# Kernel tuning notes

Hardware: AMD Instinct MI355X
Metric: run time of the kernel (lower is better)

The kernel has to match this reference:

```python
"""Hybrid bidirectional encoder trunk (2 layers), conditioned by adaLN, applied to two request groups with shared weights.

Inputs:
  x_prompt (BATCH, SEQ, D_MODEL), x_sample (DEC_BATCH, DEC_SEQ, D_MODEL)
  c_prompt (BATCH, D_MODEL), c_sample (DEC_BATCH, D_MODEL)   per-sequence conditioning vectors
  weights (shared by both groups)
Outputs: (y_prompt (BATCH, SEQ, D_MODEL), y_sample (DEC_BATCH, DEC_SEQ, D_MODEL))

Layer l even: [short gated conv (A) || Conformer conv module (B)] -> SwiGLU FFN
Layer l odd : [chunked spatial-gating MLP (C) || Fourier mixing (D)] -> SwiGLU FFN
Each sub-layer: x = x + gate * f(RMSNorm(x) * (1 + scale) + shift), (shift, scale, gate) from c.
"""
import jax, jax.numpy as jnp
from jax import lax

D_MODEL = 1024
BATCH = 8
SEQ = 8192
DEPTH = 2
DEC_BATCH = 2
DEC_SEQ = 16384

N_EVEN = (DEPTH + 1) // 2
N_ODD = DEPTH // 2
D_A = 512
D_B = 512
K_A = 3
K_B = 31
D_C = 768
H_C = 6
DH_C = D_C // H_C
CHUNK = 128
D_D = 256
G_D = 4
DG_D = D_D // G_D
D_FF = ((8 * D_MODEL // 3 + 255) // 256) * 256
N_MOD = 6
EPS = 1e-6


def rmsnorm(x, g):
    x32 = x.astype(jnp.float32)
    y = x32 * lax.rsqrt(jnp.mean(x32 * x32, axis=-1, keepdims=True) + EPS)
    return y.astype(x.dtype) * g


def layernorm(x, g, b):
    x32 = x.astype(jnp.float32)
    mu = jnp.mean(x32, axis=-1, keepdims=True)
    var = jnp.mean(jnp.square(x32 - mu), axis=-1, keepdims=True)
    y = (x32 - mu) * lax.rsqrt(var + EPS)
    return y.astype(x.dtype) * g + b


def depthwise_conv(x, w):
    k, ch = w.shape
    return lax.conv_general_dilated(
        x, w[:, None, :].astype(x.dtype), window_strides=(1,), padding=[(k // 2, k // 2)],
        dimension_numbers=("NWC", "WIO", "NWC"), feature_group_count=ch)


def mixer_ab(h, w_in, conv_a, conv_b_w, conv_b_b, ln_g, ln_b, w_out):
    p = h @ w_in
    a_b, a_c, a_x, b_val, b_gate = jnp.split(
        p, [D_A, 2 * D_A, 3 * D_A, 3 * D_A + D_B], axis=-1)
    y_a = a_b * depthwise_conv(a_c * a_x, conv_a)
    g = b_val * jax.nn.sigmoid(b_gate)
    z = depthwise_conv(g, conv_b_w) + conv_b_b
    y_b = jax.nn.silu(layernorm(z, ln_g, ln_b))
    return jnp.concatenate([y_a, y_b], axis=-1) @ w_out


def mixer_cd(h, w_in, ln_g, ln_b, w_s, b_s, w_out):
    bsz, s, _ = h.shape
    p = h @ w_in
    u, v, f = jnp.split(p, [D_C, 2 * D_C], axis=-1)
    v = layernorm(v, ln_g, ln_b)
    vc = v.reshape(bsz, s // CHUNK, CHUNK, H_C, DH_C)
    sv = jnp.einsum('hpq,bnqhd->bnphd', w_s, vc) + b_s.T[None, None, :, :, None]
    y_c = u * sv.reshape(bsz, s, D_C)
    fg = f.reshape(bsz, s, G_D, DG_D).astype(jnp.float32)
    y_d = jnp.fft.fftn(fg, axes=(1, 3), norm="ortho").real.astype(h.dtype).reshape(bsz, s, D_D)
    return jnp.concatenate([y_c, y_d], axis=-1) @ w_out


def swiglu(h, w_in, w_out):
    gate, up = jnp.split(h @ w_in, 2, axis=-1)
    return (jax.nn.silu(gate) * up) @ w_out


def trunk(x, c, ada_w, ada_b, mix_norm_g, ffn_norm_g,
          ab_w_in, ab_conv_a, ab_conv_b_w, ab_conv_b_b, ab_ln_g, ab_ln_b, ab_w_out,
          cd_w_in, cd_ln_g, cd_ln_b, cd_w_s, cd_b_s, cd_w_out,
          ffn_w_in, ffn_w_out, final_g):
    sc = jax.nn.silu(c)
    for l in range(DEPTH):
        mod = (sc @ ada_w[l] + ada_b[l])[:, None, :]
        sh1, sc1, g1, sh2, sc2, g2 = jnp.split(mod, N_MOD, axis=-1)
        h = rmsnorm(x, mix_norm_g[l]) * (1 + sc1) + sh1
        if l % 2 == 0:
            i = l // 2
            m = mixer_ab(h, ab_w_in[i], ab_conv_a[i], ab_conv_b_w[i], ab_conv_b_b[i],
                         ab_ln_g[i], ab_ln_b[i], ab_w_out[i])
        else:
            i = l // 2
            m = mixer_cd(h, cd_w_in[i], cd_ln_g[i], cd_ln_b[i], cd_w_s[i], cd_b_s[i], cd_w_out[i])
        x = x + g1 * m
        h = rmsnorm(x, ffn_norm_g[l]) * (1 + sc2) + sh2
        x = x + g2 * swiglu(h, ffn_w_in[l], ffn_w_out[l])
    return rmsnorm(x, final_g)


def setup_inputs(seed: int = 0) -> dict:
    key = jax.random.key(seed)
    ks = jax.random.split(key, 32)
    f32 = jnp.float32
    D = D_MODEL

    def nrm(k, shape, scale):
        return jax.random.normal(k, shape, f32) * scale

    return {
        "x_prompt": nrm(ks[0], (BATCH, SEQ, D), 1.0),
        "x_sample": nrm(ks[1], (DEC_BATCH, DEC_SEQ, D), 1.0),
        "c_prompt": nrm(ks[2], (BATCH, D), 1.0),
        "c_sample": nrm(ks[3], (DEC_BATCH, D), 1.0),
        "ada_w": nrm(ks[4], (DEPTH, D, N_MOD * D), D ** -0.5),
        "ada_b": nrm(ks[5], (DEPTH, N_MOD * D), 0.02),
        "mix_norm_g": 1.0 + nrm(ks[6], (DEPTH, D), 0.02),
        "ffn_norm_g": 1.0 + nrm(ks[7], (DEPTH, D), 0.02),
        "ab_w_in": nrm(ks[8], (N_EVEN, D, 3 * D_A + 2 * D_B), D ** -0.5),
        "ab_conv_a": nrm(ks[9], (N_EVEN, K_A, D_A), K_A ** -0.5),
        "ab_conv_b_w": nrm(ks[10], (N_EVEN, K_B, D_B), K_B ** -0.5),
        "ab_conv_b_b": nrm(ks[11], (N_EVEN, D_B), 0.02),
        "ab_ln_g": 1.0 + nrm(ks[12], (N_EVEN, D_B), 0.02),
        "ab_ln_b": nrm(ks[13], (N_EVEN, D_B), 0.02),
        "ab_w_out": nrm(ks[14], (N_EVEN, D_A + D_B, D), (D_A + D_B) ** -0.5),
        "cd_w_in": nrm(ks[15], (N_ODD, D, 2 * D_C + D_D), D ** -0.5),
        "cd_ln_g": 1.0 + nrm(ks[16], (N_ODD, D_C), 0.02),
        "cd_ln_b": nrm(ks[17], (N_ODD, D_C), 0.02),
        "cd_w_s": nrm(ks[18], (N_ODD, H_C, CHUNK, CHUNK), CHUNK ** -0.5),
        "cd_b_s": nrm(ks[19], (N_ODD, H_C, CHUNK), 0.02),
        "cd_w_out": nrm(ks[20], (N_ODD, D_C + D_D, D), (D_C + D_D) ** -0.5),
        "ffn_w_in": nrm(ks[21], (DEPTH, D, 2 * D_FF), D ** -0.5),
        "ffn_w_out": nrm(ks[22], (DEPTH, D_FF, D), D_FF ** -0.5),
        "final_g": 1.0 + nrm(ks[23], (D,), 0.02),
    }


def reference(x_prompt, x_sample, c_prompt, c_sample, ada_w, ada_b, mix_norm_g, ffn_norm_g,
              ab_w_in, ab_conv_a, ab_conv_b_w, ab_conv_b_b, ab_ln_g, ab_ln_b, ab_w_out,
              cd_w_in, cd_ln_g, cd_ln_b, cd_w_s, cd_b_s, cd_w_out,
              ffn_w_in, ffn_w_out, final_g):
    y_prompt = trunk(x_prompt, c_prompt, ada_w, ada_b, mix_norm_g, ffn_norm_g,
                     ab_w_in, ab_conv_a, ab_conv_b_w, ab_conv_b_b, ab_ln_g, ab_ln_b, ab_w_out,
                     cd_w_in, cd_ln_g, cd_ln_b, cd_w_s, cd_b_s, cd_w_out,
                     ffn_w_in, ffn_w_out, final_g)
    y_sample = trunk(x_sample, c_sample, ada_w, ada_b, mix_norm_g, ffn_norm_g,
                     ab_w_in, ab_conv_a, ab_conv_b_w, ab_conv_b_b, ab_ln_g, ab_ln_b, ab_w_out,
                     cd_w_in, cd_ln_g, cd_ln_b, cd_w_s, cd_b_s, cd_w_out,
                     ffn_w_in, ffn_w_out, final_g)
    return (y_prompt, y_sample)
```

## Files before the change

kernel.hip:

```cpp
#include <hip/hip_runtime.h>
#include <hip/hip_cooperative_groups.h>
#include <cstdio>
namespace cg = cooperative_groups;

namespace pg8 {
#define PG8_LAS __attribute__((address_space(3)))
typedef unsigned short bf16_t;
typedef short bf16x8 __attribute__((ext_vector_type(8)));
typedef float f32x4 __attribute__((ext_vector_type(4)));
typedef unsigned u32x4 __attribute__((ext_vector_type(4)));
constexpr int BM = 256, BK = 64, HALF = 128, HTB = HALF * BK * 2  , STAGE_BYTES = 8 * HTB, NXCD = 8, WGM = 8;

__host__ __device__ __forceinline__ int lds_byte(int r, int c) { const int st = (r >> 4) * 2 + (c >> 5), rr = r & 15, cc = c & 31, ob = rr * 64 + cc * 2; return st * 1024 + (ob ^ (((ob >> 9) & 1) << 5)); }
__host__ __device__ __forceinline__ void stage_rc(int b, int& R, int& C) { const int st = b / 1024, sb = b % 1024, swz = sb ^ (((sb >> 9) & 1) << 5); R = (st >> 1) * 16 + swz / 64; C = (st & 1) * 32 + (swz % 64) / 2; }
__host__ __device__ __forceinline__ int perm32(int rho) { const int n = rho >> 4, i = rho & 15; return 8 * (i >> 2) + 4 * n + (i & 3); }

struct Unit { int pm, pn; };
struct Gemm { const bf16_t* A; const bf16_t* Bt; int M, N, K; size_t bseq; };
__device__ __forceinline__ int seq_of_pm(int pm) { return pm < 256 ? (pm >> 5) : 8 + ((pm - 256) >> 6); }

struct StaticOrder {
    int nM, nN, nwg, G, c;
    __host__ __device__ void init(int M, int N, int G_, int c_) { nM = M / BM; nN = N / BM; nwg = nM * nN; G = G_; c = c_; }
    __host__ __device__ bool next(int i, Unit& u) const {
        const long L = (long)i * G + c; if (L >= nwg) return false;
        int wgid = (int)L; { const int q = nwg / NXCD, r = nwg % NXCD, xcd = wgid % NXCD, off = wgid / NXCD; wgid = (xcd < r ? xcd * (q + 1) : r * (q + 1) + (xcd - r) * q) + off; }
        const int nig = WGM * nN, gid = wgid / nig, fm = gid * WGM, gsz = (nM - fm) < WGM ? (nM - fm) : WGM;
        u.pm = fm + ((wgid % nig) % gsz); u.pn = (wgid % nig) / gsz; return true;
    }
    __device__ __forceinline__ void a_ready(const Unit&) const {}
    __device__ __forceinline__ void done(const Unit&) const {}
};
__device__ __forceinline__ unsigned cvt_pk_bf16(float lo, float hi) { unsigned r; asm volatile("v_cvt_pk_bf16_f32 %0, %1, %2" : "=v"(r) : "v"(lo), "v"(hi)); return r; }
template <class Epi, class Sched>
__device__ __forceinline__ void gemm_phase(PG8_LAS unsigned char* lds, const Gemm g, const Sched& S, const Epi& E) {
    int tid = threadIdx.x; asm volatile("" : "+v"(tid)); const int wid = __builtin_amdgcn_readfirstlane(tid >> 6), lane = tid & 63, wr = wid >> 2, wc = wid & 3, fr = lane & 15, fq = lane >> 4;
    const int K = g.K, nt = K / BK;
    unsigned voffA[2], voffB[2];
#pragma unroll
    for (int i = 0; i < 2; ++i) { int R, C; stage_rc(tid * 16 + i * 8192, R, C); const int Rb = Epi::PERM ? ((R & ~31) + perm32(R & 31)) : R;
        voffA[i] = (unsigned)(R * K + C) * 2u; voffB[i] = (unsigned)(Rb * K + C) * 2u; }
    const size_t kstep = (size_t)(BK * 2);
    const size_t hstep = (size_t)HALF * K * 2;
    const size_t tstep = 2 * hstep;
    const unsigned ldsw = (unsigned)wid * 1024u;
    const int aoff = lds_byte(wr * 64 + fr, fq * 8), boff = lds_byte(wc * 32 + fr, fq * 8);
#define PG8_SA(b, h) (((b) * 2 + (h)) * HTB)
#define PG8_SB(b, h) ((4 + (b) * 2 + (h)) * HTB)
#define PG8_STAGE(bufoff, gbase, voff) do { _Pragma("unroll") for (int _i = 0; _i < 2; ++_i) \
        __builtin_amdgcn_global_load_lds((const unsigned*)((const char*)(gbase) + (voff)[_i]), (PG8_LAS unsigned*)(lds + (bufoff) + ldsw + _i * 8192), 16, 0, 0); } while (0)
#define PG8_LDA(dst, b, h) do { _Pragma("unroll") for (int m = 0; m < 4; ++m) _Pragma("unroll") for (int k = 0; k < 2; ++k) dst[m][k] = *(const PG8_LAS bf16x8*)(lds + PG8_SA(b, h) + aoff + m * 2048 + k * 1024); } while (0)
#define PG8_LDB(dst, b, h) do { _Pragma("unroll") for (int n = 0; n < 2; ++n) _Pragma("unroll") for (int k = 0; k < 2; ++k) dst[n][k] = *(const PG8_LAS bf16x8*)(lds + PG8_SB(b, h) + boff + n * 2048 + k * 1024); } while (0)
#define PG8_MMA(ai, bj, At, Bt) do { __builtin_amdgcn_s_setprio(1); _Pragma("unroll") for (int m = 0; m < 4; ++m) _Pragma("unroll") for (int n = 0; n < 2; ++n) _Pragma("unroll") for (int k = 0; k < 2; ++k) \
        acc[ai][bj][m][n] = __builtin_amdgcn_mfma_f32_16x16x32_bf16(Bt[n][k], At[m][k], acc[ai][bj][m][n], 0, 0, 0); __builtin_amdgcn_s_setprio(0); } while (0)
#define PG8_WAIT_V(n) asm volatile("s_waitcnt vmcnt(" #n ")" ::: "memory")
#define PG8_WAIT_L(n) asm volatile("s_waitcnt lgkmcnt(" #n ")" ::: "memory")
#define PG8_BAR __builtin_amdgcn_s_barrier()
#define PG8_SCHED __builtin_amdgcn_sched_barrier(0)
    Unit cur, nxt; int ui = 0;
    if (!S.next(0, cur)) return;
    f32x4 acc[2][2][4][2];
#pragma unroll
    for (int a = 0; a < 2; ++a)
#pragma unroll
        for (int b = 0; b < 2; ++b)
#pragma unroll
            for (int m = 0; m < 4; ++m)
#pragma unroll
                for (int n = 0; n < 2; ++n) acc[a][b][m][n] = (f32x4){0.f, 0.f, 0.f, 0.f};
    bf16x8 At[4][2], B0[2][2], B1[2][2];
    const char* cA = (const char*)g.A + (size_t)cur.pm * tstep; const char* cB = (const char*)g.Bt + (size_t)cur.pn * tstep + (size_t)seq_of_pm(cur.pm) * g.bseq;
    S.a_ready(cur);
    PG8_STAGE(PG8_SB(0, 0), cB, voffB); PG8_STAGE(PG8_SA(0, 0), cA, voffA); PG8_STAGE(PG8_SB(0, 1), cB + hstep, voffB); PG8_STAGE(PG8_SA(0, 1), cA + hstep, voffA);
    if (wr == 1) PG8_BAR;
    PG8_WAIT_V(4); PG8_BAR;
    PG8_STAGE(PG8_SB(1, 0), cB + kstep, voffB); PG8_STAGE(PG8_SA(1, 0), cA + kstep, voffA); PG8_STAGE(PG8_SB(1, 1), cB + hstep + kstep, voffB);
    PG8_WAIT_V(6); PG8_BAR;
    for (;;) {
        const bool has_next = S.next(ui + 1, nxt);
        const char* nA = has_next ? (const char*)g.A + (size_t)nxt.pm * tstep : cA; const char* nB = has_next ? (const char*)g.Bt + (size_t)nxt.pn * tstep + (size_t)seq_of_pm(nxt.pm) * g.bseq : cB;
        for (int t = 0; t < nt; t += 2) {
            const bool last = (t == nt - 2);
            const char* a1 = cA + (size_t)(t + 1) * kstep;
            const char* a2 = last ? nA : cA + (size_t)(t + 2) * kstep; const char* b2 = last ? nB : cB + (size_t)(t + 2) * kstep;
            const char* a3 = a2 + kstep; const char* b3 = b2 + kstep;
            if (last && has_next) S.a_ready(nxt);
            PG8_LDB(B0, 0, 0); PG8_SCHED; PG8_LDA(At, 0, 0); PG8_STAGE(PG8_SA(1, 1), a1 + hstep, voffA);
            PG8_WAIT_L(8); PG8_BAR; PG8_WAIT_L(0); PG8_MMA(0, 0, At, B0); PG8_BAR; PG8_SCHED;
            PG8_LDB(B1, 0, 1); PG8_STAGE(PG8_SB(0, 0), b2, voffB);
            PG8_BAR; PG8_WAIT_L(0); PG8_MMA(0, 1, At, B1); PG8_BAR;
            PG8_LDA(At, 0, 1); PG8_STAGE(PG8_SA(0, 0), a2, voffA);
            PG8_BAR; PG8_WAIT_L(0); PG8_MMA(1, 0, At, B0); PG8_BAR; PG8_SCHED;
            PG8_STAGE(PG8_SB(0, 1), b2 + hstep, voffB);
            PG8_WAIT_V(6); PG8_BAR; PG8_MMA(1, 1, At, B1); PG8_BAR;
            PG8_LDB(B0, 1, 0); PG8_SCHED; PG8_LDA(At, 1, 0); PG8_STAGE(PG8_SA(0, 1), a2 + hstep, voffA);
            PG8_WAIT_L(8); PG8_BAR; PG8_WAIT_L(0); PG8_MMA(0, 0, At, B0); PG8_BAR; PG8_SCHED;
            PG8_LDB(B1, 1, 1); PG8_STAGE(PG8_SB(1, 0), b3, voffB);
            PG8_BAR; PG8_WAIT_L(0); PG8_MMA(0, 1, At, B1); PG8_BAR;
            PG8_LDA(At, 1, 1); PG8_STAGE(PG8_SA(1, 0), a3, voffA);
            PG8_BAR; PG8_WAIT_L(0); PG8_MMA(1, 0, At, B0); PG8_BAR; PG8_SCHED;
            PG8_STAGE(PG8_SB(1, 1), b3 + hstep, voffB);
            PG8_WAIT_V(6); PG8_BAR; PG8_MMA(1, 1, At, B1); PG8_BAR;
        }
        if constexpr (!Epi::AFTER_DRAIN) { E(acc, cur, wr, wc, fr, fq); S.done(cur); }
        if (!has_next) break;
#pragma unroll
        for (int a = 0; a < 2; ++a)
#pragma unroll
            for (int b = 0; b < 2; ++b)
#pragma unroll
                for (int m = 0; m < 4; ++m)
#pragma unroll
                    for (int n = 0; n < 2; ++n) acc[a][b][m][n] = (f32x4){0.f, 0.f, 0.f, 0.f};
        cur = nxt; cA = nA; cB = nB; ++ui;
    }
    PG8_WAIT_V(0);
    if (wr == 0) PG8_BAR;
    PG8_BAR;
    if constexpr (Epi::AFTER_DRAIN) { E.fused(acc, cur, wr, wc, fr, fq, lds, wid, lane); S.done(cur); }
#undef PG8_SA
#undef PG8_SB
#undef PG8_STAGE
#undef PG8_LDA
#undef PG8_LDB
#undef PG8_MMA
#undef PG8_WAIT_V
#undef PG8_WAIT_L
#undef PG8_BAR
#undef PG8_SCHED
}
}


using pg8::bf16_t; using pg8::bf16x8; using pg8::f32x4; using pg8::u32x4; using pg8::Unit;
typedef unsigned u32x2 __attribute__((ext_vector_type(2)));
#define LAS PG8_LAS
constexpr int T_TOK = 98304, T_P = 65536, DM = 1024, DFF = 2816;
constexpr int LDS_BYTES = 131072;
constexpr float EPSV = 1e-6f;

constexpr size_t WS_WAB_IN = 0;
constexpr size_t WS_WAB_OUT = WS_WAB_IN + (size_t)2560 * 1024 * 2;
constexpr size_t WS_WCD_IN = WS_WAB_OUT + (size_t)1024 * 1024 * 2;
constexpr size_t WS_WCD_OUT = WS_WCD_IN + (size_t)2048 * 1024 * 2;
constexpr size_t WS_WFFN_IN = WS_WCD_OUT + (size_t)1024 * 1024 * 2;
constexpr size_t WS_WFFN_OUT = WS_WFFN_IN + (size_t)2 * 5632 * 1024 * 2;
constexpr size_t WS_WS = WS_WFFN_OUT + (size_t)2 * 1024 * 2816 * 2;
constexpr size_t WS_MOD = WS_WS + (size_t)6 * 128 * 128 * 2;
constexpr size_t WS_DFT1 = WS_MOD + (size_t)2 * 10 * 6144 * 4;
constexpr size_t WS_DFT2A = WS_DFT1 + (size_t)256 * 256 * 2;
constexpr size_t WS_DFT2B = WS_DFT2A + (size_t)64 * 128 * 2;
constexpr size_t WS_H = WS_DFT2B + (size_t)128 * 256 * 2;
constexpr size_t WS_P = WS_H + (size_t)T_TOK * 1024 * 2;
constexpr size_t WS_Y1 = WS_P + (size_t)T_TOK * 2048 * 2;
constexpr size_t WS_RP = WS_P + (size_t)T_TOK * 2816 * 2;
constexpr size_t WS_BIAS = WS_RP + (size_t)4 * T_TOK * 16 * 4;
constexpr size_t WS_WF0 = WS_BIAS + (size_t)10 * (5632 + 2048 + 5632) * 4;
constexpr size_t WS_END = WS_WF0 + (size_t)10 * 5632 * 1024 * 2;
constexpr size_t DO_U = 0;
constexpr size_t DO_WCD = DO_U + (size_t)T_TOK * 1024 * 2;
constexpr size_t DO_WF1 = DO_WCD + (size_t)10 * 2048 * 1024 * 2;
constexpr size_t DO_END = DO_WF1 + (size_t)10 * 5632 * 1024 * 2;
static_assert(DO_END <= (size_t)T_TOK * 1024 * 4, "d_out scratch overflow");

#ifndef PROBE_HOT
#define PROBE_HOT 0
#endif
#ifndef PROBE_MASK
#define PROBE_MASK 0
#endif
struct Params { const float* in[24]; float* out; unsigned char* ws; int ph_lo, ph_hi; };

__device__ __forceinline__ int tid_opaque() { int t = threadIdx.x; asm volatile("" : "+v"(t)); return t; }
__device__ __forceinline__ int seq_of(int row) { return row < T_P ? (row >> 13) : 8 + ((row - T_P) >> 14); }
__device__ __forceinline__ float bf2f(unsigned short b) { return __uint_as_float(((unsigned)b) << 16); }
__device__ __forceinline__ unsigned pk2(float lo, float hi) { return pg8::cvt_pk_bf16(lo, hi); }
__device__ __forceinline__ float sigm(float x) { return __builtin_amdgcn_rcpf(1.0f + __builtin_amdgcn_exp2f(-1.44269504f * x)); }
__device__ __forceinline__ float wave_sum(float v) {
#pragma unroll
    for (int o = 32; o >= 1; o >>= 1) v += __shfl_xor(v, o);
    return v;
}

template <int KIND> struct EpiAct {
    static constexpr bool PERM = true, AFTER_DRAIN = false;
    bf16_t* O; int ldc; const float* rowpart; const float* bias; int nbias;
    __device__ __forceinline__ void operator()(const f32x4 (&acc)[2][2][4][2], const Unit& u, int wr, int wc, int fr, int fq) const {
        asm volatile("" : "+v"(fr), "+v"(fq));
        const int row0 = u.pm * 256 + wr * 64 + fr;
        float rs[2][4]; f32x4 bv[2][2];
        if (rowpart) {
#pragma unroll
            for (int ai = 0; ai < 2; ++ai)
#pragma unroll
                for (int m = 0; m < 4; ++m) { const f32x4 pv = *(const f32x4*)(rowpart + (size_t)(row0 + ai * 128 + m * 16) * 16 + 4 * fq);
                    float ss = (pv[0] + pv[1]) + (pv[2] + pv[3]); ss += __shfl_xor(ss, 16); ss += __shfl_xor(ss, 32);
                    rs[ai][m] = __builtin_amdgcn_rsqf(ss * (1.0f / 1024.0f) + EPSV); }
            const float* bp = bias + (size_t)seq_of(u.pm * 256) * nbias + u.pn * 256 + wc * 32 + 8 * fq;
#pragma unroll
            for (int bj = 0; bj < 2; ++bj)
#pragma unroll
                for (int n = 0; n < 2; ++n) bv[bj][n] = *(const f32x4*)(bp + bj * 128 + 4 * n);
        } else {
#pragma unroll
            for (int ai = 0; ai < 2; ++ai)
#pragma unroll
                for (int m = 0; m < 4; ++m) rs[ai][m] = 1.0f;
#pragma unroll
            for (int bj = 0; bj < 2; ++bj)
#pragma unroll
                for (int n = 0; n < 2; ++n) bv[bj][n] = (f32x4){0.f, 0.f, 0.f, 0.f};
        }
        int mode, colbase;
        if (KIND == 2) { mode = 0; colbase = u.pn * 256; }
        else if (KIND == 1) { mode = 3; colbase = u.pn * 128; }
        else { if (u.pn < 2) { mode = 0; colbase = u.pn * 256; } else if (u.pn < 6) { mode = 1; colbase = 512 + (u.pn - 2) * 128; } else { mode = 2; colbase = 1024 + (u.pn - 6) * 128; } }
        const int col0 = colbase + wc * 32 + 8 * fq;
#pragma unroll
        for (int ai = 0; ai < 2; ++ai)
#pragma unroll
            for (int m = 0; m < 4; ++m) { bf16_t* rowp = O + (size_t)(row0 + ai * 128 + m * 16) * ldc + col0;
                const float sc = rs[ai][m];
                const f32x4 a0 = acc[ai][0][m][0] * sc + bv[0][0], a1 = acc[ai][0][m][1] * sc + bv[0][1], b0 = acc[ai][1][m][0] * sc + bv[1][0], b1 = acc[ai][1][m][1] * sc + bv[1][1];
                if (mode == 0) {
                    u32x4 w; w.x = pk2(a0[0], a0[1]); w.y = pk2(a0[2], a0[3]); w.z = pk2(a1[0], a1[1]); w.w = pk2(a1[2], a1[3]);
                    __builtin_nontemporal_store(w, (u32x4*)rowp);
                    w.x = pk2(b0[0], b0[1]); w.y = pk2(b0[2], b0[3]); w.z = pk2(b1[0], b1[1]); w.w = pk2(b1[2], b1[3]);
                    __builtin_nontemporal_store(w, (u32x4*)(rowp + 128));
                } else {
                    float r[8];
#pragma unroll
                    for (int j = 0; j < 4; ++j) {
                        if (mode == 1) { r[j] = a0[j] * b0[j]; r[4 + j] = a1[j] * b1[j]; }
                        else if (mode == 2) { r[j] = a0[j] * sigm(b0[j]); r[4 + j] = a1[j] * sigm(b1[j]); }
                        else { r[j] = a0[j] * sigm(a0[j]) * b0[j]; r[4 + j] = a1[j] * sigm(a1[j]) * b1[j]; } }
                    u32x4 w; w.x = pk2(r[0], r[1]); w.y = pk2(r[2], r[3]); w.z = pk2(r[4], r[5]); w.w = pk2(r[6], r[7]);
                    __builtin_nontemporal_store(w, (u32x4*)rowp); }
            }
    }
};
template <bool SRC_F32> struct EpiRes {
    static constexpr bool PERM = true, AFTER_DRAIN = false;
    const float* src0; const float* src1; bf16_t* X; const float* gate; float* rowpart;
    __device__ __forceinline__ void operator()(const f32x4 (&acc)[2][2][4][2], const Unit& u, int wr, int wc, int fr, int fq) const {
        asm volatile("" : "+v"(fr), "+v"(fq));
        const int rowl = wr * 64 + fr, col0 = u.pn * 256 + wc * 32 + 8 * fq, rbase = u.pm * 256;
        const int seq = seq_of(rbase);
        const float* gp = gate + (size_t)seq * 6144 + col0;
        f32x4 gv[2][2];
#pragma unroll
        for (int bj = 0; bj < 2; ++bj)
#pragma unroll
            for (int n = 0; n < 2; ++n) gv[bj][n] = *(const f32x4*)(gp + bj * 128 + 4 * n);
        bf16_t* xb = X + (size_t)rbase * 1024 + col0;
        const float* sb = (rbase < T_P) ? src0 + (size_t)rbase * 1024 + col0 : src1 + (size_t)(rbase - T_P) * 1024 + col0;
#pragma unroll
        for (int ai = 0; ai < 2; ++ai) {
            f32x4 sv[4][2][2];
            if (SRC_F32) {
#pragma unroll
                for (int m = 0; m < 4; ++m)
#pragma unroll
                    for (int bj = 0; bj < 2; ++bj)
#pragma unroll
                        for (int n = 0; n < 2; ++n) sv[m][bj][n] = *(const f32x4*)(sb + (size_t)(rowl + ai * 128 + m * 16) * 1024 + bj * 128 + 4 * n);
            } else {
                u32x4 raw[4][2];
#pragma unroll
                for (int m = 0; m < 4; ++m)
#pragma unroll
                    for (int bj = 0; bj < 2; ++bj) raw[m][bj] = *(const u32x4*)(xb + (size_t)(rowl + ai * 128 + m * 16) * 1024 + bj * 128);
#pragma unroll
                for (int m = 0; m < 4; ++m)
#pragma unroll
                    for (int bj = 0; bj < 2; ++bj) { const u32x4 r = raw[m][bj];
                        sv[m][bj][0] = (f32x4){__uint_as_float(r.x << 16), __uint_as_float(r.x & 0xffff0000u), __uint_as_float(r.y << 16), __uint_as_float(r.y & 0xffff0000u)};
                        sv[m][bj][1] = (f32x4){__uint_as_float(r.z << 16), __uint_as_float(r.z & 0xffff0000u), __uint_as_float(r.w << 16), __uint_as_float(r.w & 0xffff0000u)}; }
            }
#pragma unroll
            for (int m = 0; m < 4; ++m) { const int rl = rowl + ai * 128 + m * 16; float ss = 0.f;
#pragma unroll
                for (int bj = 0; bj < 2; ++bj) { const f32x4 x0 = sv[m][bj][0] + gv[bj][0] * acc[ai][bj][m][0], x1 = sv[m][bj][1] + gv[bj][1] * acc[ai][bj][m][1];
                    ss += (x0[0] * x0[0] + x0[1] * x0[1]) + (x0[2] * x0[2] + x0[3] * x0[3]) + (x1[0] * x1[0] + x1[1] * x1[1]) + (x1[2] * x1[2] + x1[3] * x1[3]);
                    u32x4 w; w.x = pk2(x0[0], x0[1]); w.y = pk2(x0[2], x0[3]); w.z = pk2(x1[0], x1[1]); w.w = pk2(x1[2], x1[3]);
                    *(u32x4*)(xb + (size_t)rl * 1024 + bj * 128) = w; }
                ss += __shfl_xor(ss, 16); ss += __shfl_xor(ss, 32);
                if (fq == 0) rowpart[(size_t)(rbase + rl) * 16 + u.pn * 4 + wc] = ss; }
            asm volatile("" ::: "memory");
        }
    }
};

__device__ __forceinline__ int map_ab(int n0) {
    if (n0 < 512) return n0;
    if (n0 < 1536) { const int q = (n0 - 512) >> 8, r = (n0 - 512) & 255; return r < 128 ? 512 + 128 * q + r : 1024 + 128 * q + (r - 128); }
    const int q = (n0 - 1536) >> 8, r = (n0 - 1536) & 255; return r < 128 ? 1536 + 128 * q + r : 2048 + 128 * q + (r - 128);
}
__device__ __forceinline__ int map_ffn(int n0) { const int q = n0 >> 8, r = n0 & 255; return r < 128 ? 128 * q + r : 2816 + 128 * q + (r - 128); }

__device__ __forceinline__ void tile_load(const float* __restrict__ src, int ld, int c0, int k0, float* tile) {
    const int tid = tid_opaque();
#pragma unroll
    for (int p = 0; p < 2; ++p) { const int r = (tid >> 4) + p * 32, c4 = (tid & 15) * 4;
        const f32x4 v = *(const f32x4*)(src + (size_t)(k0 + r) * ld + c0 + c4);
        float* t = tile + r * 65 + c4; t[0] = v[0]; t[1] = v[1]; t[2] = v[2]; t[3] = v[3]; }
}
__device__ __forceinline__ void tile_store_t(const float* tile, bf16_t* __restrict__ dst, int ldd, int n0, int k0) {
    const int tid = tid_opaque(), n = tid >> 3, k8 = (tid & 7) * 8;
    float f[8];
#pragma unroll
    for (int i = 0; i < 8; ++i) f[i] = tile[(k8 + i) * 65 + n];
    u32x4 w; w.x = pk2(f[0], f[1]); w.y = pk2(f[2], f[3]); w.z = pk2(f[4], f[5]); w.w = pk2(f[6], f[7]);
    *(u32x4*)(dst + (size_t)(n0 + n) * ldd + k0 + k8) = w;
}

__device__ void phase_prep(const Params& p, unsigned char* smem) {
    const int tid = tid_opaque(), lane = tid & 63, wave = tid >> 6, G = gridDim.x, bid = blockIdx.x;
// ... 281 lines not shown
                float q = d0[0] * d0[0] + d0[1] * d0[1] + d0[2] * d0[2] + d0[3] * d0[3] + d1[0] * d1[0] + d1[1] * d1[1] + d1[2] * d1[2] + d1[3] * d1[3];
                q = wave_sum(q); const float rstd = __builtin_amdgcn_rsqf(q * (1.0f / 512.0f) + EPSV);
                float r[8];
#pragma unroll
                for (int e = 0; e < 8; ++e) { const float d = e < 4 ? d0[e & 3] : d1[e & 3]; const float y = d * rstd * lg[e] + lb[e]; r[e] = y * sigm(y); }
                u32x4 o; o.x = pk2(r[0], r[1]); o.y = pk2(r[2], r[3]); o.z = pk2(r[4], r[5]); o.w = pk2(r[6], r[7]);
                *(u32x4*)(U + (size_t)(t0 + grp * 16 + t) * 1024 + 512 + lane * 8) = o; }
            __syncthreads();
        }
    }
}

__device__ void phase_sg(const Params& p, unsigned char* smem) {
    const int tid = tid_opaque(), lane = tid & 63, wave = tid >> 6, fr = lane & 15, fq = lane >> 4;
    const bf16_t* P1 = (const bf16_t*)(p.ws + WS_P);
    bf16_t* U = (bf16_t*)((unsigned char*)p.out + DO_U);
    const bf16_t* Wsb = (const bf16_t*)(p.ws + WS_WS);
    float* st = (float*)smem;
    bf16_t* vnT = (bf16_t*)(smem + 1024);
    constexpr int PITCH = 136;
    for (int chunk = blockIdx.x; chunk < T_TOK / 128; chunk += gridDim.x) {
        const int t0 = chunk * 128;
#pragma unroll 1
        for (int half = 0; half < 2; ++half) {
            u32x4 av[8], bv[8];
#pragma unroll
            for (int tt = 0; tt < 8; ++tt) { const int q = wave * 16 + half * 8 + tt; const bf16_t* vp = P1 + (size_t)(t0 + q) * 2048 + 768;
                av[tt] = *(const u32x4*)(vp + lane * 8); bv[tt] = (u32x4){0u, 0u, 0u, 0u}; if (lane < 32) bv[tt] = *(const u32x4*)(vp + 512 + lane * 8); }
#pragma unroll
            for (int tt = 0; tt < 8; ++tt) { const int q = wave * 16 + half * 8 + tt; const u32x4 a = av[tt], b = bv[tt];
                float s = 0.f, ss = 0.f;
#pragma unroll
                for (int e = 0; e < 4; ++e) { const float x0 = __uint_as_float(a[e] << 16), x1 = __uint_as_float(a[e] & 0xffff0000u), y0 = __uint_as_float(b[e] << 16), y1 = __uint_as_float(b[e] & 0xffff0000u);
                    s += (x0 + x1) + (y0 + y1); ss += (x0 * x0 + x1 * x1) + (y0 * y0 + y1 * y1); }
                s = wave_sum(s); ss = wave_sum(ss);
                const float mu = s * (1.0f / 768.0f); const float var = ss * (1.0f / 768.0f) - mu * mu;
                if (lane == 0) { st[q * 2] = mu; st[q * 2 + 1] = __builtin_amdgcn_rsqf(fmaxf(var, 0.f) + EPSV); } }
        }
        __syncthreads();
        for (int h = 0; h < 6; ++h) {
            const int pp = wave * 16 + fr; const size_t tokoff = (size_t)(t0 + pp);
            bf16x8 wf[4];
#pragma unroll
            for (int kk = 0; kk < 4; ++kk) wf[kk] = *(const bf16x8*)(Wsb + (size_t)(h * 128 + pp) * 128 + kk * 32 + fq * 8);
            u32x2 uu[8];
#pragma unroll
            for (int mt = 0; mt < 8; ++mt) uu[mt] = *(const u32x2*)(P1 + tokoff * 2048 + h * 128 + mt * 16 + 4 * fq);
            const float bsv = p.in[19][h * 128 + pp];
            u32x4 va[4];
#pragma unroll
            for (int j = 0; j < 4; ++j) { const int item = tid + 512 * j, q = item & 127, dc = item >> 7; va[j] = *(const u32x4*)(P1 + (size_t)(t0 + q) * 2048 + 768 + h * 128 + dc * 8); }
#pragma unroll
            for (int j = 0; j < 4; ++j) { const int item = tid + 512 * j, q = item & 127, dc = item >> 7;
                const u32x4 a = va[j];
                const float mu = st[q * 2], rs = st[q * 2 + 1];
                const float* lg = p.in[16] + h * 128 + dc * 8; const float* lb = p.in[17] + h * 128 + dc * 8;
#pragma unroll
                for (int e = 0; e < 8; ++e) { const float x = (e & 1) ? __uint_as_float(a[e >> 1] & 0xffff0000u) : __uint_as_float(a[e >> 1] << 16);
                    const float y = (x - mu) * rs * lg[e] + lb[e];
                    vnT[(dc * 8 + e) * PITCH + q] = (bf16_t)(pk2(y, 0.f) & 0xffffu); } }
            __syncthreads();
#pragma unroll
            for (int mt = 0; mt < 8; ++mt) { f32x4 acc = (f32x4){0.f, 0.f, 0.f, 0.f};
#pragma unroll
                for (int kk = 0; kk < 4; ++kk) { const bf16x8 af = *(const bf16x8*)(vnT + (mt * 16 + fr) * PITCH + kk * 32 + fq * 8);
                    acc = __builtin_amdgcn_mfma_f32_16x16x32_bf16(af, wf[kk], acc, 0, 0, 0); }
                const int col = h * 128 + mt * 16 + 4 * fq;
                const u32x2 u2 = uu[mt];
                const float u0 = __uint_as_float(u2.x << 16), u1 = __uint_as_float(u2.x & 0xffff0000u), u2f = __uint_as_float(u2.y << 16), u3 = __uint_as_float(u2.y & 0xffff0000u);
                u32x2 o; o.x = pk2(u0 * (acc[0] + bsv), u1 * (acc[1] + bsv)); o.y = pk2(u2f * (acc[2] + bsv), u3 * (acc[3] + bsv));
                *(u32x2*)(U + tokoff * 1024 + col) = o; }
            __syncthreads();
        }
    }
}

__device__ void phase_fft1(const Params& p, unsigned char* smem) {
    const int tid = tid_opaque(), lane = tid & 63, wave = tid >> 6, fr = lane & 15, fq = lane >> 4;
    const bf16_t* P1 = (const bf16_t*)(p.ws + WS_P);
    bf16_t* Y1 = (bf16_t*)(p.ws + WS_Y1);
    const bf16_t* D1 = (const bf16_t*)(p.ws + WS_DFT1);
    bf16_t* BT = (bf16_t*)smem;
    constexpr int PITCH = 264;
    bf16x8 af[2][8];
#pragma unroll
    for (int i = 0; i < 2; ++i)
#pragma unroll
        for (int kk = 0; kk < 8; ++kk) af[i][kk] = *(const bf16x8*)(D1 + (size_t)(i * 128 + wave * 16 + fr) * 256 + kk * 32 + fq * 8);
    for (int u = blockIdx.x; u < 3072; u += gridDim.x) {
        int seq, rem, N2, tokbase;
        if (u < 2048) { seq = u >> 8; rem = u & 255; N2 = 64; tokbase = seq * 8192; } else { const int u2 = u - 2048; seq = 8 + (u2 >> 9); rem = u2 & 511; N2 = 128; tokbase = T_P + (seq - 8) * 16384; }
        const int b = rem >> 2, cblk = rem & 3;
#pragma unroll
        for (int j = 0; j < 4; ++j) { const int item = tid + 512 * j, a = item & 127, rest = item >> 7, part = rest >> 3, ch8 = rest & 7;
            const u32x4 v = *(const u32x4*)(P1 + (size_t)(tokbase + a * N2 + b) * 2048 + 1536 + part * 256 + cblk * 64 + ch8 * 8);
#pragma unroll
            for (int e = 0; e < 8; ++e) BT[(ch8 * 8 + e) * PITCH + part * 128 + a] = (bf16_t)((e & 1) ? (v[e >> 1] >> 16) : (v[e >> 1] & 0xffffu)); }
        __syncthreads();
        f32x4 acc[2][4];
#pragma unroll
        for (int i = 0; i < 2; ++i)
#pragma unroll
            for (int nt = 0; nt < 4; ++nt) acc[i][nt] = (f32x4){0.f, 0.f, 0.f, 0.f};
#pragma unroll
        for (int kk = 0; kk < 8; ++kk)
#pragma unroll
            for (int nt = 0; nt < 4; ++nt) { const bf16x8 bfr = *(const bf16x8*)(BT + (nt * 16 + fr) * PITCH + kk * 32 + fq * 8);
                acc[0][nt] = __builtin_amdgcn_mfma_f32_16x16x32_bf16(bfr, af[0][kk], acc[0][nt], 0, 0, 0);
                acc[1][nt] = __builtin_amdgcn_mfma_f32_16x16x32_bf16(bfr, af[1][kk], acc[1][nt], 0, 0, 0); }
        const int ka = wave * 16 + fr, S = N2 * 128;
        const float rev = (float)((ka * b) & (S - 1)) / (float)S; const float cw = __builtin_amdgcn_cosf(rev), sw = __builtin_amdgcn_sinf(rev);
        bf16_t* yp = Y1 + (size_t)(tokbase + ka * N2 + b) * 512 + cblk * 64 + 4 * fq;
#pragma unroll
        for (int nt = 0; nt < 4; ++nt) { const f32x4 yr = acc[0][nt], yi = acc[1][nt];
            const f32x4 zr = yr * cw + yi * sw, zi = yi * cw - yr * sw;
            u32x2 o; o.x = pk2(zr[0], zr[1]); o.y = pk2(zr[2], zr[3]); *(u32x2*)(yp + nt * 16) = o;
            o.x = pk2(zi[0], zi[1]); o.y = pk2(zi[2], zi[3]); *(u32x2*)(yp + 256 + nt * 16) = o; }
        __syncthreads();
    }
}
__device__ void phase_fft2(const Params& p, unsigned char* smem) {
    const int tid = tid_opaque(), lane = tid & 63, wave = tid >> 6, fr = lane & 15, fq = lane >> 4;
    const bf16_t* Y1 = (const bf16_t*)(p.ws + WS_Y1);
    bf16_t* U = (bf16_t*)((unsigned char*)p.out + DO_U);
    bf16_t* BT = (bf16_t*)smem;
    constexpr int PITCH = 264;
    for (int u = blockIdx.x; u < 5120; u += gridDim.x) {
        int seq, N2, tokbase, lg2; const bf16_t* D2;
        if (u < 4096) { seq = u >> 9; N2 = 64; lg2 = 6; tokbase = seq * 8192; D2 = (const bf16_t*)(p.ws + WS_DFT2A); } else { seq = 8 + ((u - 4096) >> 9); N2 = 128; lg2 = 7; tokbase = T_P + (seq - 8) * 16384; D2 = (const bf16_t*)(p.ws + WS_DFT2B); }
        const int rem = u & 511, ka = rem >> 2, cblk = rem & 3;
        const int nitems = N2 * 16;
        for (int item = tid; item < nitems; item += 512) { const int b = item & (N2 - 1), rest = item >> lg2, part = rest >> 3, ch8 = rest & 7;
            const u32x4 v = *(const u32x4*)(Y1 + (size_t)(tokbase + ka * N2 + b) * 512 + part * 256 + cblk * 64 + ch8 * 8);
#pragma unroll
            for (int e = 0; e < 8; ++e) BT[(ch8 * 8 + e) * PITCH + part * N2 + b] = (bf16_t)((e & 1) ? (v[e >> 1] >> 16) : (v[e >> 1] & 0xffffu)); }
        __syncthreads();
        const int nb = (N2 == 128) ? wave : (wave & 3), mt0 = (N2 == 128) ? 0 : 2 * (wave >> 2), nmt = (N2 == 128) ? 4 : 2, ksteps = N2 >> 4, K2 = 2 * N2;
        f32x4 acc[4];
#pragma unroll
        for (int i = 0; i < 4; ++i) acc[i] = (f32x4){0.f, 0.f, 0.f, 0.f};
        for (int kk = 0; kk < ksteps; ++kk) { const bf16x8 df = *(const bf16x8*)(D2 + (size_t)(nb * 16 + fr) * K2 + kk * 32 + fq * 8);
#pragma unroll
            for (int i = 0; i < 4; ++i) if (i < nmt) { const bf16x8 bfr = *(const bf16x8*)(BT + ((mt0 + i) * 16 + fr) * PITCH + kk * 32 + fq * 8);
                acc[i] = __builtin_amdgcn_mfma_f32_16x16x32_bf16(bfr, df, acc[i], 0, 0, 0); } }
        const float scale = (N2 == 128) ? 9.765625e-4f : 1.3810679e-3f;
        const int kb = nb * 16 + fr;
        bf16_t* up = U + (size_t)(tokbase + ka + 128 * kb) * 1024 + 768 + cblk * 64 + 4 * fq;
#pragma unroll
        for (int i = 0; i < 4; ++i) if (i < nmt) { const f32x4 y = acc[i] * scale; u32x2 o; o.x = pk2(y[0], y[1]); o.y = pk2(y[2], y[3]); *(u32x2*)(up + (mt0 + i) * 16) = o; }
        __syncthreads();
    }
}

__device__ __forceinline__ int opaque(int v) { int r; asm volatile("s_mov_b32 %0, %1" : "=s"(r) : "s"(v)); return r; }
__global__ void __launch_bounds__(512, 2) fwd_mega(Params p) {
    extern __shared__ __attribute__((aligned(16))) unsigned char smem[];
    cg::grid_group grid = cg::this_grid();
    LAS unsigned char* lds = (LAS unsigned char*)smem;
    unsigned char* ws = p.ws;
    const int lo = p.ph_lo, hi = p.ph_hi, G = gridDim.x, bid = blockIdx.x;
    const float* mod = (const float*)(ws + WS_MOD);
    bf16_t* H = (bf16_t*)(ws + WS_H);
    bf16_t* P = (bf16_t*)(ws + WS_P);
    float* out = p.out;
    bf16_t* U = (bf16_t*)((unsigned char*)p.out + DO_U);
    bf16_t* X = H;
    float* rowpart = (float*)(ws + WS_RP);
    const float* biasb = (const float*)(ws + WS_BIAS);
    bool first = true;
#pragma unroll 1
    for (int ph = lo; ph < hi; ++ph) {
        if (ph == 5 || ph == 8 || ph == 13) continue;
#if PROBE_MASK
        for (int rep = 0; rep < (((PROBE_MASK >> ph) & 1) ? 2 : 1); ++rep) {
#endif
        if (!first) grid.sync();
        first = false;
        const int l = ph >= 8 ? 1 : 0;
        const float* modl = mod + (size_t)l * 61440;
        if (ph == 0) phase_prep(p, smem);
        else if (ph == 1) { phase_wscaled(p, smem); phase_bias(p, smem); phase_norm(p.in[0], p.in[1], mod, 1, 0, H); }
        else if (ph == 2) { pg8::Gemm g{H, (const bf16_t*)(ws + WS_WAB_IN), T_TOK, opaque(2560), opaque(1024), 0}; pg8::StaticOrder S; S.init(T_TOK, g.N, G, bid);
            EpiAct<0> E{P, 1536, nullptr, nullptr, 0}; pg8::gemm_phase<EpiAct<0>, pg8::StaticOrder>(lds, g, S, E); }
#if PROBE_HOT
        else if (ph == 3) { { struct HotOrder : pg8::StaticOrder { __device__ bool next(int i, Unit& u) const { if (!pg8::StaticOrder::next(i, u)) return false; u.pm = 0; u.pn = u.pn % PROBE_HOT; return true; } };
            pg8::Gemm g{H, (const bf16_t*)(ws + WS_WAB_IN), T_TOK, opaque(2560), opaque(1024), 0}; HotOrder S; S.init(T_TOK, g.N, G, bid);
            EpiAct<2> E{(bf16_t*)(ws + WS_END), 2560, nullptr, nullptr, 0}; pg8::gemm_phase<EpiAct<2>, HotOrder>(lds, g, S, E); }
            grid.sync(); phase_conv(p, smem); }
#else
        else if (ph == 3) phase_conv(p, smem);
#endif
        else if (ph == 4) { pg8::Gemm g{U, (const bf16_t*)(ws + WS_WAB_OUT), T_TOK, opaque(1024), opaque(1024), 0}; pg8::StaticOrder S; S.init(T_TOK, g.N, G, bid);
            EpiRes<true> E{p.in[0], p.in[1], X, mod + 2 * 1024, rowpart}; pg8::gemm_phase<EpiRes<true>, pg8::StaticOrder>(lds, g, S, E); }
        else if (ph == 7 || ph == 12 || ph == 15) {
            const bool ffn = (ph != 12);
            const bf16_t* A = ffn ? P : U;
            const bf16_t* Bt = ph == 12 ? (const bf16_t*)(ws + WS_WCD_OUT) : (const bf16_t*)(ws + WS_WFFN_OUT) + (size_t)l * 1024 * 2816;
            pg8::Gemm g{A, Bt, T_TOK, opaque(1024), opaque(ffn ? DFF : 1024), 0}; pg8::StaticOrder S; S.init(T_TOK, g.N, G, bid);
            const int ri = ph == 7 ? 1 : ph == 12 ? 2 : 3;
            EpiRes<false> E{nullptr, nullptr, X, modl + (ffn ? 5 : 2) * 1024, rowpart + (size_t)ri * T_TOK * 16};
            pg8::gemm_phase<EpiRes<false>, pg8::StaticOrder>(lds, g, S, E);
        }
        else if (ph == 6 || ph == 14) { const bf16_t* Bt = l == 0 ? (const bf16_t*)(ws + WS_WF0) : (const bf16_t*)((unsigned char*)p.out + DO_WF1);
            pg8::Gemm g{X, Bt, T_TOK, opaque(5632), opaque(1024), (size_t)5632 * 1024 * 2}; pg8::StaticOrder S; S.init(T_TOK, g.N, G, bid);
            EpiAct<1> E{P, DFF, rowpart + (size_t)(l == 0 ? 0 : 2) * T_TOK * 16, biasb + (l == 0 ? 0 : 56320 + 20480), 5632}; pg8::gemm_phase<EpiAct<1>, pg8::StaticOrder>(lds, g, S, E); }
        else if (ph == 9) { pg8::Gemm g{X, (const bf16_t*)((unsigned char*)p.out + DO_WCD), T_TOK, opaque(2048), opaque(1024), (size_t)2048 * 1024 * 2}; pg8::StaticOrder S; S.init(T_TOK, g.N, G, bid);
            EpiAct<2> E{P, 2048, rowpart + (size_t)1 * T_TOK * 16, biasb + 56320, 2048}; pg8::gemm_phase<EpiAct<2>, pg8::StaticOrder>(lds, g, S, E); }
        else if (ph == 10) { phase_sg(p, smem); __syncthreads(); phase_fft1(p, smem); }
        else if (ph == 11) phase_fft2(p, smem);
        else if (ph == 16) phase_final(out, X, rowpart + (size_t)3 * T_TOK * 16, p.in[23]);
#if PROBE_MASK
        }
#endif
    }
}

#ifndef N_LAUNCH_SPLIT
#define N_LAUNCH_SPLIT 0
#endif
extern "C" void kernel_launch(void* const* d_in, const int* in_sizes, int n_in, void* d_out, int out_size, void* d_ws, size_t ws_size, hipStream_t stream) {
    static int grid = 0;
    if (grid == 0) {
        if (n_in != 24 || ws_size < WS_END) { fprintf(stderr, "kernel_launch: unexpected n_in %d or ws_size %zu (need %zu)\n", n_in, ws_size, (size_t)WS_END); grid = -1; return; }
        int dev = 0, cus = 0, per_cu = 0;
        hipGetDevice(&dev);
        hipDeviceGetAttribute(&cus, hipDeviceAttributeMultiprocessorCount, dev);
        if (hipFuncSetAttribute((const void*)fwd_mega, hipFuncAttributeMaxDynamicSharedMemorySize, LDS_BYTES) != hipSuccess) { fprintf(stderr, "kernel_launch: hipFuncSetAttribute failed\n"); grid = -1; return; }
        if (hipOccupancyMaxActiveBlocksPerMultiprocessor(&per_cu, (const void*)fwd_mega, 512, LDS_BYTES) != hipSuccess || per_cu < 1) { fprintf(stderr, "kernel_launch: occupancy query says %d\n", per_cu); per_cu = 1; }
        (void)hipGetLastError();
        grid = cus;
        if (grid > 256) grid = 256;
    }
    if (grid < 0) return;
    Params p{};
    for (int i = 0; i < 24; ++i) p.in[i] = (const float*)d_in[i];
    p.out = (float*)d_out; p.ws = (unsigned char*)d_ws;
#if N_LAUNCH_SPLIT
    for (int ph = 0; ph < 17; ++ph) { p.ph_lo = ph; p.ph_hi = ph + 1; void* args[] = {&p};
        hipError_t e = hipLaunchCooperativeKernel((const void*)fwd_mega, dim3(grid), dim3(512), args, LDS_BYTES, stream);
        if (e != hipSuccess) { fprintf(stderr, "cooperative launch failed: %s (grid %d)\n", hipGetErrorString(e), grid); break; } }
#else
    p.ph_lo = 0; p.ph_hi = 17; void* args[] = {&p};
    hipError_t e = hipLaunchCooperativeKernel((const void*)fwd_mega, dim3(grid), dim3(512), args, LDS_BYTES, stream);
    if (e != hipSuccess) fprintf(stderr, "cooperative launch failed: %s (grid %d)\n", hipGetErrorString(e), grid);
#endif
}
```

Measured before the change: 6.205 ms.

## Replace grid.sync with hierarchical per-XCD atomic barrier between phases

After the first phase boundary, the persistent cooperative kernel uses a custom two-level barrier in place of cooperative-groups grid.sync. Workgroups first arrive on a per-XCD counter, and the last arriver on each XCD then meets the other XCDs on a top-level counter, with agent-scope fences and a spin timeout. The aim is to cut the cost of the roughly dozen grid-wide syncs between phases. In exchange it adds a memset per launch, extra LDS bytes for cached counts, and a risk of weaker memory ordering or a timeout breaking out of the barrier early.

```diff
diff --git a/kernel.hip b/kernel.hip
--- a/kernel.hip
+++ b/kernel.hip
@@ -136,7 +136,7 @@
 typedef unsigned u32x2 __attribute__((ext_vector_type(2)));
 #define LAS PG8_LAS
 constexpr int T_TOK = 98304, T_P = 65536, DM = 1024, DFF = 2816;
-constexpr int LDS_BYTES = 131072;
+constexpr int LDS_BYTES = 131072 + 16;
 constexpr float EPSV = 1e-6f;
 
 constexpr size_t WS_WAB_IN = 0;
@@ -156,13 +156,17 @@
 constexpr size_t WS_RP = WS_P + (size_t)T_TOK * 2816 * 2;
 constexpr size_t WS_BIAS = WS_RP + (size_t)4 * T_TOK * 16 * 4;
 constexpr size_t WS_WF0 = WS_BIAS + (size_t)10 * (5632 + 2048 + 5632) * 4;
-constexpr size_t WS_END = WS_WF0 + (size_t)10 * 5632 * 1024 * 2;
+constexpr size_t WS_BAR = WS_WF0 + (size_t)10 * 5632 * 1024 * 2;
+constexpr size_t WS_END = WS_BAR + 16384;
 constexpr size_t DO_U = 0;
 constexpr size_t DO_WCD = DO_U + (size_t)T_TOK * 1024 * 2;
 constexpr size_t DO_WF1 = DO_WCD + (size_t)10 * 2048 * 1024 * 2;
 constexpr size_t DO_END = DO_WF1 + (size_t)10 * 5632 * 1024 * 2;
 static_assert(DO_END <= (size_t)T_TOK * 1024 * 4, "d_out scratch overflow");
 
+#ifndef PROBE_SYNCS
+#define PROBE_SYNCS 0
+#endif
 #ifndef PROBE_HOT
 #define PROBE_HOT 0
 #endif
@@ -750,6 +754,68 @@
     }
 }
 
+
+#define XB_TMO      128
+#define XB_XCNT(j)  (256  + 64 * (j))
+#define XB_XSUB(j)  (1280 + 64 * (j))
+#define XB_XGEN(j)  (2304 + 64 * (j))
+#define XB_TOP      3328
+#define XB_TOPGEN   3392
+#define XCD_BAR_WORDS 3456
+#define XB_SPIN_CAP (1u << 22)
+__device__ __forceinline__ unsigned xb_ld(unsigned* p)              { return __hip_atomic_load(p, __ATOMIC_RELAXED, __HIP_MEMORY_SCOPE_AGENT); }
+__device__ __forceinline__ unsigned xb_add(unsigned* p, unsigned v) { return __hip_atomic_fetch_add(p, v, __ATOMIC_RELAXED, __HIP_MEMORY_SCOPE_AGENT); }
+__device__ __forceinline__ unsigned xb_xcc_id() { return (unsigned)__builtin_amdgcn_s_getreg((3 << 11) | 20) & 0xFu; }
+#define XB_SPIN(cond, bar) do { unsigned _sp = 0; while (cond) { __builtin_amdgcn_s_sleep(1); \
+    if ((++_sp & 255u) == 0u) { if (xb_ld(&(bar)[XB_TMO])) break; if (_sp > XB_SPIN_CAP) { atomicAdd(&(bar)[XB_TMO], 1u); break; } } } } while (0)
+struct XcdBarrier { unsigned* bar; unsigned x; volatile LAS unsigned* st; };
+__device__ __forceinline__ XcdBarrier xcd_barrier_post(unsigned* bar, volatile LAS unsigned* st) {
+    XcdBarrier b; b.bar = bar; b.x = xb_xcc_id(); b.st = st;
+    if (threadIdx.x == 0) (void)xb_add(&bar[XB_XCNT(b.x)], 1u);
+    return b;
+}
+__device__ __forceinline__ void xcd_barrier_complete(unsigned* bar, unsigned x, unsigned& nloc, unsigned& nx) {
+    const unsigned G = gridDim.x * gridDim.y * gridDim.z;
+    unsigned sum, cnt, mine, sp = 0u;
+    for (;;) {
+        sum = 0u; cnt = 0u; mine = 0u;
+#pragma unroll
+        for (unsigned j = 0; j < 16; ++j) { const unsigned c = xb_ld(&bar[XB_XCNT(j)]); sum += c; cnt += (c > 0u) ? 1u : 0u; mine = (j == x) ? c : mine; }
+        if (sum == G) break;
+        __builtin_amdgcn_s_sleep(1);
+        if ((++sp & 255u) == 0u) { if (xb_ld(&bar[XB_TMO])) break; if (sp > XB_SPIN_CAP) { atomicAdd(&bar[XB_TMO], 1u); break; } }
+    }
+    nloc = mine > 0u ? mine : 1u; nx = cnt > 0u ? cnt : 1u;
+}
+__device__ __forceinline__ void xcd_barrier(const XcdBarrier& b) {
+    asm volatile("s_waitcnt vmcnt(0)" ::: "memory");
+    __syncthreads();
+    if (threadIdx.x == 0) {
+        unsigned* bar = b.bar;
+        __builtin_amdgcn_s_waitcnt(0);
+        unsigned nloc = b.st[0], nx = b.st[1];
+        if (nloc == 0u) { xcd_barrier_complete(bar, b.x, nloc, nx); b.st[0] = nloc; b.st[1] = nx; }
+        const unsigned old = xb_add(&bar[XB_XSUB(b.x)], 1u);
+        const unsigned gen = old / nloc;
+        if (old + 1u == (gen + 1u) * nloc) {
+            __builtin_amdgcn_fence(__ATOMIC_RELEASE, "agent");
+            asm volatile("s_waitcnt vmcnt(0)" ::: "memory");
+            const unsigned og = xb_add(&bar[XB_TOP], 1u);
+            const unsigned tg = og / nx;
+            if (og + 1u == (tg + 1u) * nx) xb_add(&bar[XB_TOPGEN], 1u);
+            else XB_SPIN(xb_ld(&bar[XB_TOPGEN]) == tg, bar);
+            __builtin_amdgcn_fence(__ATOMIC_ACQUIRE, "agent");
+            xb_add(&bar[XB_XGEN(b.x)], 1u);
+            asm volatile("s_waitcnt vmcnt(0)" ::: "memory");
+        } else {
+            XB_SPIN(xb_ld(&bar[XB_XGEN(b.x)]) == gen, bar);
+            __builtin_amdgcn_fence(__ATOMIC_ACQUIRE, "agent");
+            asm volatile("s_waitcnt vmcnt(0)" ::: "memory");
+        }
+    }
+    __syncthreads();
+}
+
 __device__ __forceinline__ int opaque(int v) { int r; asm volatile("s_mov_b32 %0, %1" : "=s"(r) : "s"(v)); return r; }
 __global__ void __launch_bounds__(512, 2) fwd_mega(Params p) {
     extern __shared__ __attribute__((aligned(16))) unsigned char smem[];
@@ -766,13 +832,21 @@
     float* rowpart = (float*)(ws + WS_RP);
     const float* biasb = (const float*)(ws + WS_BIAS);
     bool first = true;
+    volatile LAS unsigned* xst = (volatile LAS unsigned*)(lds + 131072);
+    if (threadIdx.x == 0) { xst[0] = 0u; xst[1] = 0u; }
+    __syncthreads();
+    XcdBarrier xbar = xcd_barrier_post((unsigned*)(ws + WS_BAR), xst);
+    int nseam = 0;
+#if PROBE_SYNCS
+    for (int i = 0; i < PROBE_SYNCS; ++i) grid.sync();
+#endif
 #pragma unroll 1
     for (int ph = lo; ph < hi; ++ph) {
         if (ph == 5 || ph == 8 || ph == 13) continue;
 #if PROBE_MASK
         for (int rep = 0; rep < (((PROBE_MASK >> ph) & 1) ? 2 : 1); ++rep) {
 #endif
-        if (!first) grid.sync();
+        if (!first) { if (nseam == 0) grid.sync(); else xcd_barrier(xbar); ++nseam; }
         first = false;
         const int l = ph >= 8 ? 1 : 0;
         const float* modl = mod + (size_t)l * 61440;
@@ -838,6 +912,7 @@
         hipError_t e = hipLaunchCooperativeKernel((const void*)fwd_mega, dim3(grid), dim3(512), args, LDS_BYTES, stream);
         if (e != hipSuccess) { fprintf(stderr, "cooperative launch failed: %s (grid %d)\n", hipGetErrorString(e), grid); break; } }
 #else
+    if (hipMemsetAsync((char*)d_ws + WS_BAR, 0, 16384, stream) != hipSuccess) { fprintf(stderr, "kernel_launch: memset of barrier words failed\n"); return; }
     p.ph_lo = 0; p.ph_hi = 17; void* args[] = {&p};
     hipError_t e = hipLaunchCooperativeKernel((const void*)fwd_mega, dim3(grid), dim3(512), args, LDS_BYTES, stream);
     if (e != hipSuccess) fprintf(stderr, "cooperative launch failed: %s (grid %d)\n", hipGetErrorString(e), grid);
```

Result: no change. 6.088 ms (-1.9%).
